# Kernel tuning notes

Hardware: AMD Instinct MI355X
Metric: run time of the kernel (lower is better)

## Reference

```python
import math
import jax, jax.numpy as jnp
from jax import lax

D_MODEL = 1024
BATCH = 8
SEQ = 2048
DEPTH = 4
DEC_BATCH = 128
DEC_SEQ = 8

N_MIXERS = 2
N_HGRN = (DEPTH + 1) // 2
N_RWKV = DEPTH // 2
MIX_W = D_MODEL
HG_HEADS = 8
HG_DK = MIX_W // HG_HEADS
HG_DV = MIX_W // HG_HEADS
HG_CHUNK = 64
RW_N = 64
RW_HEADS = MIX_W // RW_N
RW_DECAY_LORA = 64
RW_ICL_LORA = 64
RW_VRES_LORA = 32
RW_LNX_EPS = 64e-5
MEM_LEN = 256
X_HEADS = 4
X_DH = 128
CROSS_W = X_HEADS * X_DH
BRANCH_W = MIX_W + CROSS_W
IN_COLS = 3 * MIX_W + CROSS_W + BRANCH_W
NORM_EPS = 1e-6
LOG_FLOOR = 1e-30


F32 = jnp.float32


def rmsnorm(x, g):
    xf = x.astype(F32)
    xf = xf * lax.rsqrt(jnp.mean(xf * xf, axis=-1, keepdims=True) + NORM_EPS)
    return (xf * g.astype(F32)).astype(x.dtype)


def memory_kv(mem, g, w):
    kv = rmsnorm(mem, g) @ w
    k, v = jnp.split(kv, 2, axis=-1)
    B, M = mem.shape[0], mem.shape[1]
    return k.reshape(B, M, X_HEADS, X_DH), v.reshape(B, M, X_HEADS, X_DH)


def cross_attend(q, mk, mv):
    B, T = q.shape[0], q.shape[1]
    q = q.reshape(B, T, X_HEADS, X_DH)
    s = jnp.einsum('bthd,bmhd->bhtm', q, mk.astype(q.dtype)).astype(F32) * (X_DH ** -0.5)
    p = jax.nn.softmax(s, axis=-1).astype(q.dtype)
    o = jnp.einsum('bhtm,bmhd->bthd', p, mv.astype(q.dtype))
    return o.reshape(B, T, CROSS_W)


def hgrn2_scan(q, k, v, logf, s0):
    B, T, H, DK = q.shape
    C = math.gcd(T, HG_CHUNK)
    n = T // C

    def to_chunks(a):
        return a.reshape(B, n, C, H, a.shape[-1]).transpose(1, 0, 3, 2, 4)

    causal = jnp.tril(jnp.ones((C, C), dtype=bool))[:, :, None]

    def step(S, inp):
        qc, kc, vc, gc = inp
        b = jnp.cumsum(gc, axis=2)
        diff = b[:, :, :, None, :] - b[:, :, None, :, :]
        decay = jnp.where(causal, jnp.exp(jnp.where(causal, diff, 0.0)), 0.0)
        att = jnp.einsum('bhtsd,bhsd->bhts', qc[:, :, :, None, :] * decay, kc)
        o = jnp.einsum('bhts,bhse->bhte', att, vc) + jnp.einsum('bhtd,bhde->bhte', qc * jnp.exp(b), S)
        b_last = b[:, :, -1:, :]
        S = jnp.exp(b_last[:, :, 0, :])[..., None] * S + jnp.einsum('bhsd,bhse->bhde', kc * jnp.exp(b_last - b), vc)
        return S, o

    S, o = lax.scan(step, s0, (to_chunks(q), to_chunks(k), to_chunks(v), to_chunks(logf)))
    o = o.transpose(1, 0, 3, 2, 4).reshape(B, T, H, v.shape[-1])
    return o, S


def hgrn2_mixer(h, w_in_l, lb, onorm_g, s0):
    B, T, _ = h.shape
    proj = h @ w_in_l
    qz = proj[..., :MIX_W].astype(F32)
    fz = proj[..., MIX_W:2 * MIX_W].astype(F32)
    iv = proj[..., 2 * MIX_W:3 * MIX_W].astype(F32)
    rest = proj[..., 3 * MIX_W:]
    q = jax.nn.silu(qz)
    f = lb + (1.0 - lb) * jax.nn.sigmoid(fz)
    logf = jnp.log(jnp.maximum(f, LOG_FLOOR))
    k = (1.0 - lb) * jax.nn.sigmoid(-fz)
    hd = lambda t: t.reshape(B, T, HG_HEADS, -1)
    o, S = hgrn2_scan(hd(q), hd(k), hd(iv), hd(logf), s0.astype(F32))
    o = rmsnorm(o, onorm_g)
    return o.reshape(B, T, MIX_W).astype(h.dtype), rest, S.astype(s0.dtype)


def rwkv7_scan(r, w, k, v, a, b, s0):
    def step(S, inp):
        r_t, w_t, k_t, v_t, a_t, b_t = inp
        sa = jnp.einsum('bhij,bhj->bhi', S, a_t)
        S = S * w_t[:, :, None, :] + sa[..., None] * b_t[:, :, None, :] + v_t[..., None] * k_t[:, :, None, :]
        y = jnp.einsum('bhij,bhj->bhi', S, r_t)
        return S, y

    tm = lambda t: t.transpose(1, 0, 2, 3)
    S, y = lax.scan(step, s0, (tm(r), tm(w), tm(k), tm(v), tm(a), tm(b)))
    return tm(y), S


def rwkv7_mixer(h, prev, w_in_l, j, p, v_first, s0):
    B, T, D = h.shape
    h_prev = jnp.concatenate([prev[:, None, :].astype(h.dtype), h[:, :-1]], axis=1)
    dx = h_prev - h
    mu = p['rw_mu'][j].astype(h.dtype)
    xr = h + dx * mu[0]
    xw = h + dx * mu[1]
    xk = h + dx * mu[2]
    xv = h + dx * mu[3]
    xa = h + dx * mu[4]
    r = (xr @ w_in_l[:, :MIX_W]).astype(F32)
    k = (xk @ w_in_l[:, MIX_W:2 * MIX_W]).astype(F32)
    v = (xv @ w_in_l[:, 2 * MIX_W:3 * MIX_W]).astype(F32)
    rest = h @ w_in_l[:, 3 * MIX_W:]
    w = -jax.nn.softplus(-(p['rw_w0'][j] + jnp.tanh(xw @ p['rw_w1'][j]) @ p['rw_w2'][j]).astype(F32)) - 0.5
    decay = jnp.exp(-jnp.exp(w))
    if v_first is None:
        v_first = v
    else:
        m = j - 1
        v = v + (v_first - v) * jax.nn.sigmoid((p['rw_v0'][m] + (xv @ p['rw_v1'][m]) @ p['rw_v2'][m]).astype(F32))
    a = jax.nn.sigmoid((p['rw_a0'][j] + (xa @ p['rw_a1'][j]) @ p['rw_a2'][j]).astype(F32))
    hd = lambda t: t.reshape(B, T, RW_HEADS, RW_N)
    kk = hd(k * p['rw_kk'][j].astype(F32))
    kk = kk / jnp.maximum(jnp.sqrt(jnp.sum(kk * kk, axis=-1, keepdims=True)), 1e-12)
    k = k * (1.0 + (a - 1.0) * p['rw_ka'][j].astype(F32))
    rh, kh, vh = hd(r), hd(k), hd(v)
    y, S = rwkv7_scan(rh, hd(decay), kh, vh, -kk, kk * hd(a), s0.astype(F32))
    mean = jnp.mean(y, axis=-1, keepdims=True)
    var = jnp.mean(jnp.square(y - mean), axis=-1, keepdims=True)
    y = ((y - mean) * lax.rsqrt(var + RW_LNX_EPS)).reshape(B, T, D)
    y = y * p['rw_lnx_g'][j].astype(F32) + p['rw_lnx_b'][j].astype(F32)
    bonus = jnp.sum(rh * kh * p['rw_rk'][j].astype(F32), axis=-1, keepdims=True) * vh
    y = y + bonus.reshape(B, T, D)
    return y.astype(h.dtype), rest, S.astype(s0.dtype), h[:, -1], v_first


def trunk(x, mem_k, mem_v, s_hgrn, s_rwkv, s_shift, p):
    lbs = jax.nn.softmax(p['hg_lb'].astype(F32), axis=0)
    lbs = jnp.cumsum(lbs, axis=0) - lbs[0]
    new_h, new_r, new_s = [], [], []
    v_first = None
    for i in range(DEPTH):
        h = rmsnorm(x, p['norm_g'][i])
        j = i // N_MIXERS
        if i % N_MIXERS == 0:
            mix, rest, S = hgrn2_mixer(h, p['w_in'][i], lbs[j], p['hg_onorm_g'][j], s_hgrn[j])
            new_h.append(S)
        else:
            mix, rest, S, last, v_first = rwkv7_mixer(h, s_shift[j], p['w_in'][i], j, p, v_first, s_rwkv[j])
            new_r.append(S)
            new_s.append(last.astype(s_shift.dtype))
        xq = rest[..., :CROSS_W]
        gate = rest[..., CROSS_W:]
        xo = cross_attend(xq, mem_k[i], mem_v[i])
        branch = jnp.concatenate([mix, xo], axis=-1) * jax.nn.silu(gate)
        x = x + branch @ p['w_out'][i]
    y = rmsnorm(x, p['final_g'])
    return y, jnp.stack(new_h), jnp.stack(new_r), jnp.stack(new_s)


def setup_inputs(seed: int = 0) -> dict:
    key = jax.random.key(seed)
    ks = iter(jax.random.split(key, 40))
    nrm = lambda shape, scale: jax.random.normal(next(ks), shape, F32) * scale
    uni = lambda shape, lo, hi: jax.random.uniform(next(ks), shape, F32, lo, hi)
    return {
        'x_prompt': nrm((BATCH, SEQ, D_MODEL), 1.0),
        'x_sample': nrm((DEC_BATCH, DEC_SEQ, D_MODEL), 1.0),
        'mem_prompt': nrm((BATCH, MEM_LEN, D_MODEL), 1.0),
        'state_hgrn': nrm((N_HGRN, DEC_BATCH, HG_HEADS, HG_DK, HG_DV), 0.5),
        'state_rwkv': nrm((N_RWKV, DEC_BATCH, RW_HEADS, RW_N, RW_N), 0.3),
        'state_shift': nrm((N_RWKV, DEC_BATCH, D_MODEL), 1.0),
        'cache_mem_k': nrm((DEPTH, DEC_BATCH, MEM_LEN, X_HEADS, X_DH), 1.0),
        'cache_mem_v': nrm((DEPTH, DEC_BATCH, MEM_LEN, X_HEADS, X_DH), 1.0),
        'norm_g': 1.0 + nrm((DEPTH, D_MODEL), 0.02),
        'w_in': nrm((DEPTH, D_MODEL, IN_COLS), D_MODEL ** -0.5),
        'w_out': nrm((DEPTH, BRANCH_W, D_MODEL), BRANCH_W ** -0.5),
        'mem_norm_g': 1.0 + nrm((DEPTH, D_MODEL), 0.02),
        'w_mem_kv': nrm((DEPTH, D_MODEL, 2 * CROSS_W), D_MODEL ** -0.5),
        'hg_lb': nrm((N_HGRN, MIX_W), 0.1),
        'hg_onorm_g': 1.0 + nrm((N_HGRN, HG_DV), 0.02),
        'rw_mu': uni((N_RWKV, 5, D_MODEL), 0.0, 1.0),
        'rw_w0': uni((N_RWKV, D_MODEL), -4.0, 0.0),
        'rw_w1': nrm((N_RWKV, D_MODEL, RW_DECAY_LORA), D_MODEL ** -0.5),
        'rw_w2': nrm((N_RWKV, RW_DECAY_LORA, D_MODEL), 0.5 * RW_DECAY_LORA ** -0.5),
        'rw_a0': nrm((N_RWKV, D_MODEL), 0.1),
        'rw_a1': nrm((N_RWKV, D_MODEL, RW_ICL_LORA), D_MODEL ** -0.5),
        'rw_a2': nrm((N_RWKV, RW_ICL_LORA, D_MODEL), 0.5 * RW_ICL_LORA ** -0.5),
        'rw_v0': nrm((N_RWKV - 1, D_MODEL), 0.1),
        'rw_v1': nrm((N_RWKV - 1, D_MODEL, RW_VRES_LORA), D_MODEL ** -0.5),
        'rw_v2': nrm((N_RWKV - 1, RW_VRES_LORA, D_MODEL), 0.5 * RW_VRES_LORA ** -0.5),
        'rw_kk': 0.85 + nrm((N_RWKV, D_MODEL), 0.02),
        'rw_ka': 1.0 + nrm((N_RWKV, D_MODEL), 0.02),
        'rw_rk': nrm((N_RWKV, RW_HEADS, RW_N), 0.1),
        'rw_lnx_g': 1.0 + nrm((N_RWKV, D_MODEL), 0.02),
        'rw_lnx_b': nrm((N_RWKV, D_MODEL), 0.02),
        'final_g': 1.0 + nrm((D_MODEL,), 0.02),
    }


def reference(x_prompt, x_sample, mem_prompt, state_hgrn, state_rwkv, state_shift, cache_mem_k, cache_mem_v,
              norm_g, w_in, w_out, mem_norm_g, w_mem_kv, hg_lb, hg_onorm_g, rw_mu, rw_w0, rw_w1, rw_w2,
              rw_a0, rw_a1, rw_a2, rw_v0, rw_v1, rw_v2, rw_kk, rw_ka, rw_rk, rw_lnx_g, rw_lnx_b, final_g):
    p = dict(norm_g=norm_g, w_in=w_in, w_out=w_out, hg_lb=hg_lb, hg_onorm_g=hg_onorm_g, rw_mu=rw_mu,
             rw_w0=rw_w0, rw_w1=rw_w1, rw_w2=rw_w2, rw_a0=rw_a0, rw_a1=rw_a1, rw_a2=rw_a2,
             rw_v0=rw_v0, rw_v1=rw_v1, rw_v2=rw_v2, rw_kk=rw_kk, rw_ka=rw_ka, rw_rk=rw_rk,
             rw_lnx_g=rw_lnx_g, rw_lnx_b=rw_lnx_b, final_g=final_g)
    mk, mv = [], []
    for i in range(DEPTH):
        k_i, v_i = memory_kv(mem_prompt, mem_norm_g[i], w_mem_kv[i])
        mk.append(k_i)
        mv.append(v_i)
    mem_k_p = jnp.stack(mk)
    mem_v_p = jnp.stack(mv)
    B = x_prompt.shape[0]
    dt = x_prompt.dtype
    z_h = jnp.zeros((N_HGRN, B, HG_HEADS, HG_DK, HG_DV), dt)
    z_r = jnp.zeros((N_RWKV, B, RW_HEADS, RW_N, RW_N), dt)
    z_s = jnp.zeros((N_RWKV, B, D_MODEL), dt)
    y_prompt, sh_p, sr_p, ss_p = trunk(x_prompt, mem_k_p, mem_v_p, z_h, z_r, z_s, p)
    y_sample, sh_s, sr_s, ss_s = trunk(x_sample, cache_mem_k, cache_mem_v, state_hgrn, state_rwkv, state_shift, p)
    return (y_prompt, y_sample, sh_p, sr_p, ss_p, mem_k_p, mem_v_p, sh_s, sr_s, ss_s)
```

## Files before the change

kernel.hip:

```cpp
#include <hip/hip_runtime.h>
#include <hip/hip_cooperative_groups.h>
#include <cstdio>
#include <cstdint>
namespace cg = cooperative_groups;

#ifndef COOP
#define COOP 1
#endif
#ifndef PROBE_SUB
#define PROBE_SUB 0
#endif
#ifndef PROBE_MASK
#define PROBE_MASK 0u
#endif

typedef unsigned short bfr;
typedef short bf16x8 __attribute__((ext_vector_type(8)));
typedef short bf16x4 __attribute__((ext_vector_type(4)));
typedef float f32x4 __attribute__((ext_vector_type(4)));
typedef unsigned u32x2 __attribute__((ext_vector_type(2)));
typedef unsigned u32x4 __attribute__((ext_vector_type(4)));

constexpr int NTOK = 17408, NPR = 16384, DM = 1024, INC = 5120, BRW = 1536;
constexpr int LDS_BYTES = 139264;
constexpr size_t O_YP = 0, O_SHP = 17825792, O_SRP = 19922944, O_SSP = 20971520, O_MK = 20987904, O_MV = 25182208,
                 O_SHS = 29376512, O_SRS = 62930944, O_SSS = 79708160;
constexpr size_t WS_CTRL = 0;
constexpr size_t WS_WTIN = 4096;
constexpr size_t WTIN_L = (size_t)5888 * 1024;
constexpr size_t WS_WTOUT = WS_WTIN + 4 * WTIN_L * 2;
constexpr size_t WS_WTMEM = WS_WTOUT + (size_t)4 * 1024 * 1536 * 2;
constexpr size_t WS_W2T = WS_WTMEM + (size_t)4 * 1024 * 1024 * 2;
constexpr size_t WS_MEMN = WS_W2T + (size_t)2 * 3072 * 256 * 2;
constexpr size_t WS_XRES = WS_MEMN + (size_t)4 * 2048 * 1024 * 2;
constexpr size_t HA_SZ = (size_t)NTOK * 1024;
constexpr size_t WS_HA = WS_XRES + (size_t)NTOK * 1024 * 4;
constexpr size_t WS_PROJ = WS_HA + 6 * HA_SZ * 2;
constexpr size_t WS_ALORA = WS_PROJ + (size_t)NTOK * INC * 2;
constexpr size_t WS_LUP = WS_ALORA + (size_t)NTOK * 256 * 2;
constexpr size_t WS_VFIRST = WS_LUP + (size_t)NTOK * 3072 * 2;
constexpr size_t WS_BRANCH = WS_VFIRST + HA_SZ * 2;
constexpr size_t WS_PART = WS_BRANCH + (size_t)NTOK * BRW * 2;
constexpr size_t WS_END = WS_PART + (size_t)5 * 1024 * 1024 * 4;

struct Params {
  const float* in[31];
  float* out;
  char* ws;
  int ph_lo, ph_hi;
};
enum { I_XP = 0, I_XS, I_MEM, I_SH, I_SR, I_SS, I_CK, I_CV, I_NG, I_WIN, I_WOUT, I_MNG, I_WMEM, I_LB, I_ONG, I_MU, I_W0, I_W1, I_W2,
       I_A0, I_A1, I_A2, I_V0, I_V1, I_V2, I_KK, I_KA, I_RK, I_LG, I_LBI, I_FG };

__device__ __forceinline__ unsigned cvt_pk(float lo, float hi) { unsigned r; asm("v_cvt_pk_bf16_f32 %0, %1, %2" : "=v"(r) : "v"(lo), "v"(hi)); return r; }
__device__ __forceinline__ bfr f2bf(float f) { return (bfr)(cvt_pk(f, 0.f) & 0xffff); }
__device__ __forceinline__ float bf2f(unsigned h) { return __uint_as_float(h << 16); }
__device__ __forceinline__ float bflo(unsigned w) { return __uint_as_float(w << 16); }
__device__ __forceinline__ float bfhi(unsigned w) { return __uint_as_float(w & 0xffff0000u); }
__device__ __forceinline__ float frcp(float x) { return __builtin_amdgcn_rcpf(x); }
__device__ __forceinline__ float sigmoidf_(float x) { return frcp(1.f + __expf(-x)); }
template <int CTRL> __device__ __forceinline__ float dppf(float x) {
  return __builtin_bit_cast(float, __builtin_amdgcn_update_dpp(0, __builtin_bit_cast(int, x), CTRL, 0xf, 0xf, true));
}
__device__ __forceinline__ float wave_sum(float v) {
  v += dppf<0xB1>(v); v += dppf<0x4E>(v); v += dppf<0x141>(v); v += dppf<0x140>(v);
  const int iv = __builtin_bit_cast(int, v);
  float r = __builtin_bit_cast(float, __builtin_amdgcn_readlane(iv, 0));
  r += __builtin_bit_cast(float, __builtin_amdgcn_readlane(iv, 16));
  r += __builtin_bit_cast(float, __builtin_amdgcn_readlane(iv, 32));
  r += __builtin_bit_cast(float, __builtin_amdgcn_readlane(iv, 48));
  return r;
}
__device__ __forceinline__ float bperm(float v, int srclane) { return __builtin_bit_cast(float, __builtin_amdgcn_ds_bpermute(srclane << 2, __builtin_bit_cast(int, v))); }
__device__ __forceinline__ float sum8(float v) {
  v += dppf<0xB1>(v);
  v += dppf<0x4E>(v);
  v += dppf<0x141>(v);
  return v;
}
__device__ __forceinline__ const float* pin(const Params& p, int i) { asm volatile("" : "+s"(i)); return p.in[i]; }
__device__ __forceinline__ const float* xin_row(const Params& p, int g) {
  return g < NPR ? pin(p, I_XP) + (size_t)g * DM : pin(p, I_XS) + (size_t)(g - NPR) * DM;
}

__device__ __forceinline__ int tidx() { int t = threadIdx.x; asm volatile("" : "+v"(t)); return t; }
__device__ __forceinline__ int bidx() { int b = blockIdx.x; asm volatile("" : "+s"(b)); return b; }
__device__ __forceinline__ int wperm(int n) { const int c = n & 31; return (n & ~31) + ((c >> 2) & 1) * 16 + (c >> 3) * 4 + (c & 3); }

__device__ __forceinline__ void transpose_job(const float* __restrict__ src, int Ks, int Ns, bfr* __restrict__ dst, int ldd, int rot) {
  extern __shared__ __attribute__((aligned(16))) char smem[];
  bfr* T = (bfr*)smem;
  const int tid = tidx();
  const int tn = Ns >> 6, ntile = (Ks >> 6) * tn;
  const int G = gridDim.x;
  for (int tile = (bidx() + rot) % G; tile < ntile; tile += G) {
    const int k0 = (tile / tn) << 6, n0 = (tile % tn) << 6;
    const int kl = tid >> 3, nc = (tid & 7) << 3;
    const float* s = src + (size_t)(k0 + kl) * Ns + n0 + nc;
    const float4 a = *(const float4*)s, b = *(const float4*)(s + 4);
    __syncthreads();
    T[(nc + 0) * 72 + kl] = f2bf(a.x); T[(nc + 1) * 72 + kl] = f2bf(a.y); T[(nc + 2) * 72 + kl] = f2bf(a.z); T[(nc + 3) * 72 + kl] = f2bf(a.w);
    T[(nc + 4) * 72 + kl] = f2bf(b.x); T[(nc + 5) * 72 + kl] = f2bf(b.y); T[(nc + 6) * 72 + kl] = f2bf(b.z); T[(nc + 7) * 72 + kl] = f2bf(b.w);
    __syncthreads();
    const int nl = tid >> 3, kc = (tid & 7) << 3;
    const u32x4 v = *(const u32x4*)(T + nl * 72 + kc);
    *(u32x4*)(dst + (size_t)wperm(n0 + nl) * ldd + k0 + kc) = v;
  }
}

__device__ __forceinline__ void prologue(const Params& p) {
  const int tid = tidx(), wid = tid >> 6, lane = tid & 63;
  const int G = gridDim.x;
  char* ws = p.ws;
  int rot = 0;
  for (int l = 0; l < 4; ++l) {
    transpose_job(pin(p, I_WIN) + (size_t)l * DM * INC, DM, INC, (bfr*)(ws + WS_WTIN) + l * WTIN_L, DM, rot); rot = (rot + G - (1280 % G)) % G;
    transpose_job(pin(p, I_WOUT) + (size_t)l * BRW * DM, BRW, DM, (bfr*)(ws + WS_WTOUT) + (size_t)l * DM * BRW, BRW, rot); rot = (rot + G - (384 % G)) % G;
    transpose_job(pin(p, I_WMEM) + (size_t)l * DM * DM, DM, DM, (bfr*)(ws + WS_WTMEM) + (size_t)l * DM * DM, DM, rot); rot = (rot + G - (256 % G)) % G;
  }
  const int gt = bidx() * 512 + tid, nth = G * 512;
  for (int j = 0; j < 2; ++j) {
    bfr* dst = (bfr*)(ws + WS_WTIN) + (size_t)(2 * j + 1) * WTIN_L + (size_t)5120 * 1024;
    const float* w1 = pin(p, I_W1) + (size_t)j * 1024 * 64;
    const float* a1 = pin(p, I_A1) + (size_t)j * 1024 * 64;
    const float* v1 = pin(p, I_V1);
    for (int it = gt; it < 768 * 128; it += nth) {
      const int n = it % 768, kc = it / 768;
      const int seg = n >> 8, c = n & 255;
      float v[8];
#pragma unroll
      for (int e = 0; e < 8; ++e) {
        const int k = kc * 8 + e;
        float x = 0.f;
        if (seg == 0) { if (c < 64) x = w1[k * 64 + c]; }
        else if (seg == 1) { if (c < 64) x = a1[k * 64 + c]; }
        else { if (j == 1 && c < 32) x = v1[k * 32 + c]; }
        v[e] = x;
      }
      u32x4 o; o.x = cvt_pk(v[0], v[1]); o.y = cvt_pk(v[2], v[3]); o.z = cvt_pk(v[4], v[5]); o.w = cvt_pk(v[6], v[7]);
      *(u32x4*)(dst + (size_t)wperm(n) * 1024 + kc * 8) = o;
    }
    bfr* d2 = (bfr*)(ws + WS_W2T) + (size_t)j * 3072 * 256;
    const float* w2 = pin(p, I_W2) + (size_t)j * 64 * 1024;
    const float* a2 = pin(p, I_A2) + (size_t)j * 64 * 1024;
    const float* v2 = pin(p, I_V2);
    for (int it = gt; it < 3072 * 32; it += nth) {
      const int n = it % 3072, kc = it / 3072;
      const int seg = n >> 10, c = n & 1023;
      float v[8];
#pragma unroll
      for (int e = 0; e < 8; ++e) {
        const int k = kc * 8 + e;
        float x = 0.f;
        if (seg == 0) { if (k < 64) x = w2[k * 1024 + c]; }
        else if (seg == 1) { if (k >= 64 && k < 128) x = a2[(k - 64) * 1024 + c]; }
        else { if (j == 1 && k >= 128 && k < 160) x = v2[(k - 128) * 1024 + c]; }
        v[e] = x;
      }
      u32x4 o; o.x = cvt_pk(v[0], v[1]); o.y = cvt_pk(v[2], v[3]); o.z = cvt_pk(v[4], v[5]); o.w = cvt_pk(v[6], v[7]);
      *(u32x4*)(d2 + (size_t)wperm(n) * 256 + kc * 8) = o;
    }
  }
  const int gw = bidx() * 8 + wid, nw = G * 8;
  for (int row = gw; row < 2048 + NTOK; row += nw) {
    const bool ismem = row < 2048;
    const float* src = ismem ? pin(p, I_MEM) + (size_t)row * DM : xin_row(p, row - 2048);
    float4 x[4]; float ss = 0.f;
#pragma unroll
    for (int i = 0; i < 4; ++i) { x[i] = *(const float4*)(src + lane * 4 + i * 256); ss += x[i].x * x[i].x + x[i].y * x[i].y + x[i].z * x[i].z + x[i].w * x[i].w; }
    ss = wave_sum(ss);
    const float rs = rsqrtf(ss * (1.f / 1024.f) + 1e-6f);
    if (ismem) {
      for (int l = 0; l < 4; ++l) {
        bfr* dst = (bfr*)(ws + WS_MEMN) + ((size_t)l * 2048 + row) * DM;
#pragma unroll
        for (int i = 0; i < 4; ++i) {
          const float4 g = *(const float4*)(pin(p, I_MNG) + l * DM + lane * 4 + i * 256);
          u32x2 o; o.x = cvt_pk(x[i].x * rs * g.x, x[i].y * rs * g.y); o.y = cvt_pk(x[i].z * rs * g.z, x[i].w * rs * g.w);
          *(u32x2*)(dst + lane * 4 + i * 256) = o;
        }
      }
    } else {
      float* xr = (float*)(ws + WS_XRES) + (size_t)(row - 2048) * DM;
#pragma unroll
      for (int i = 0; i < 4; ++i) *(float4*)(xr + lane * 4 + i * 256) = x[i];
      bfr* dst = (bfr*)(ws + WS_HA) + (size_t)(row - 2048) * DM;
#pragma unroll
      for (int i = 0; i < 4; ++i) {
        const float4 g = *(const float4*)(pin(p, I_NG) + lane * 4 + i * 256);
        u32x2 o; o.x = cvt_pk(x[i].x * rs * g.x, x[i].y * rs * g.y); o.y = cvt_pk(x[i].z * rs * g.z, x[i].w * rs * g.w);
        *(u32x2*)(dst + lane * 4 + i * 256) = o;
      }
    }
  }
}

__device__ __forceinline__ void load_xrow(const Params& p, const int g, const int lane, float4 (&x)[4]) {
  const float* s = (const float*)(p.ws + WS_XRES) + (size_t)g * DM;
#pragma unroll
  for (int i = 0; i < 4; ++i) x[i] = *(const float4*)(s + lane * 4 + i * 256);
  if (g >= NPR) {
#pragma unroll
    for (int k = 0; k < 5; ++k) {
      const float* q = (const float*)(p.ws + WS_PART) + ((size_t)k * 1024 + (g - NPR)) * DM;
#pragma unroll
      for (int i = 0; i < 4; ++i) { const float4 t = *(const float4*)(q + lane * 4 + i * 256); x[i].x += t.x; x[i].y += t.y; x[i].z += t.z; x[i].w += t.w; }
    }
  }
}
__device__ __forceinline__ void prep_phase(const Params& p, int l) {
  const int tid = tidx(), wid = tid >> 6, lane = tid & 63;
  const bool rw = (l & 1);
  const int j = l >> 1;
  const float* xres = (const float*)(p.ws + WS_XRES);
  bfr* hA = (bfr*)(p.ws + WS_HA);
  const float* ng = pin(p, I_NG) + l * DM;
  const float* mu = pin(p, I_MU) + (size_t)j * 5 * DM;
  const int gw = bidx() * 8 + wid, nw = gridDim.x * 8;
  for (int task = gw; task < NPR / 4 + 128; task += nw) {
    const int g0 = task < NPR / 4 ? task * 4 : NPR + (task - NPR / 4) * 8;
    const int nrows = task < NPR / 4 ? 4 : 8;
    float hp[16];
    if (rw) {
      const bool smp = g0 >= NPR;
      const int t0 = smp ? ((g0 - NPR) & 7) : (g0 & 2047);
      if (t0 == 0) {
        if (smp) {
          const float* s = pin(p, I_SS) + ((size_t)j * 128 + ((g0 - NPR) >> 3)) * DM;
#pragma unroll
          for (int i = 0; i < 4; ++i) { const float4 v = *(const float4*)(s + lane * 4 + i * 256); hp[i * 4] = v.x; hp[i * 4 + 1] = v.y; hp[i * 4 + 2] = v.z; hp[i * 4 + 3] = v.w; }
        } else {
#pragma unroll
          for (int i = 0; i < 16; ++i) hp[i] = 0.f;
        }
      } else {
        float4 x[4]; float ss = 0.f;
        load_xrow(p, g0 - 1, lane, x);
#pragma unroll
        for (int i = 0; i < 4; ++i) ss += x[i].x * x[i].x + x[i].y * x[i].y + x[i].z * x[i].z + x[i].w * x[i].w;
        ss = wave_sum(ss);
        const float rs = rsqrtf(ss * (1.f / 1024.f) + 1e-6f);
#pragma unroll
        for (int i = 0; i < 4; ++i) {
          const float4 g = *(const float4*)(ng + lane * 4 + i * 256);
          hp[i * 4] = x[i].x * rs * g.x; hp[i * 4 + 1] = x[i].y * rs * g.y; hp[i * 4 + 2] = x[i].z * rs * g.z; hp[i * 4 + 3] = x[i].w * rs * g.w;
        }
      }
    }
    for (int r = 0; r < nrows; ++r) {
      const int g = g0 + r;
      float4 x[4]; float ss = 0.f;
      load_xrow(p, g, lane, x);
      if (g >= NPR) {
        float* xw = (float*)(p.ws + WS_XRES) + (size_t)g * DM;
#pragma unroll
        for (int i = 0; i < 4; ++i) *(float4*)(xw + lane * 4 + i * 256) = x[i];
      }
#pragma unroll
      for (int i = 0; i < 4; ++i) ss += x[i].x * x[i].x + x[i].y * x[i].y + x[i].z * x[i].z + x[i].w * x[i].w;
      ss = wave_sum(ss);
      const float rs = rsqrtf(ss * (1.f / 1024.f) + 1e-6f);
      float h[16];
#pragma unroll
      for (int i = 0; i < 4; ++i) {
        const float4 gg = *(const float4*)(ng + lane * 4 + i * 256);
        h[i * 4] = x[i].x * rs * gg.x; h[i * 4 + 1] = x[i].y * rs * gg.y; h[i * 4 + 2] = x[i].z * rs * gg.z; h[i * 4 + 3] = x[i].w * rs * gg.w;
        u32x2 o; o.x = cvt_pk(h[i * 4], h[i * 4 + 1]); o.y = cvt_pk(h[i * 4 + 2], h[i * 4 + 3]);
        *(u32x2*)(hA + (size_t)g * DM + lane * 4 + i * 256) = o;
      }
      if (rw) {
#pragma unroll
        for (int m = 0; m < 5; ++m) {
          bfr* dst = hA + (size_t)(1 + m) * HA_SZ + (size_t)g * DM;
#pragma unroll
          for (int i = 0; i < 4; ++i) {
            const float4 mm = *(const float4*)(mu + m * DM + lane * 4 + i * 256);
            const float a0 = h[i * 4] + (hp[i * 4] - h[i * 4]) * mm.x, a1 = h[i * 4 + 1] + (hp[i * 4 + 1] - h[i * 4 + 1]) * mm.y;
            const float a2 = h[i * 4 + 2] + (hp[i * 4 + 2] - h[i * 4 + 2]) * mm.z, a3 = h[i * 4 + 3] + (hp[i * 4 + 3] - h[i * 4 + 3]) * mm.w;
            u32x2 o; o.x = cvt_pk(a0, a1); o.y = cvt_pk(a2, a3);
            *(u32x2*)(dst + lane * 4 + i * 256) = o;
          }
        }
        const bool smp = g >= NPR;
        const int t = smp ? ((g - NPR) & 7) : (g & 2047);
        if (t == (smp ? 7 : 2047)) {
          float* o = p.out + (smp ? O_SSS + ((size_t)j * 128 + ((g - NPR) >> 3)) * DM : O_SSP + ((size_t)j * 8 + (g >> 11)) * DM);
#pragma unroll
          for (int i = 0; i < 4; ++i) *(float4*)(o + lane * 4 + i * 256) = make_float4(h[i * 4], h[i * 4 + 1], h[i * 4 + 2], h[i * 4 + 3]);
        }
#pragma unroll
        for (int i = 0; i < 16; ++i) hp[i] = h[i];
      }
    }
  }
}

__device__ __forceinline__ void final_phase(const Params& p) {
  const int tid = tidx(), wid = tid >> 6, lane = tid & 63;
  const float* xres = (const float*)(p.ws + WS_XRES);
  const float* fg = pin(p, I_FG);
  const int gw = bidx() * 8 + wid, nw = gridDim.x * 8;
  for (int g = gw; g < NTOK; g += nw) {
    float4 x[4]; float ss = 0.f;
    load_xrow(p, g, lane, x);
#pragma unroll
    for (int i = 0; i < 4; ++i) ss += x[i].x * x[i].x + x[i].y * x[i].y + x[i].z * x[i].z + x[i].w * x[i].w;
    ss = wave_sum(ss);
    const float rs = rsqrtf(ss * (1.f / 1024.f) + 1e-6f);
    float* o = p.out + O_YP + (size_t)g * DM;
#pragma unroll
    for (int i = 0; i < 4; ++i) {
      const float4 gg = *(const float4*)(fg + lane * 4 + i * 256);
      *(float4*)(o + lane * 4 + i * 256) = make_float4(x[i].x * rs * gg.x, x[i].y * rs * gg.y, x[i].z * rs * gg.z, x[i].w * rs * gg.w);
    }
  }
}

constexpr int BM = 256, BK = 64, HALF = 128, HT = HALF * BK;
__device__ __forceinline__ int lds_byte(int r, int c) {
  int st = (r >> 4) * 2 + (c >> 5), rr = r & 15, cc = c & 31, ob = rr * 64 + cc * 2;
  return st * 1024 + (ob ^ (((ob >> 9) & 1) << 5));
}
__device__ __forceinline__ void stage_rc(int b, int& R, int& C) {
  int st = b / 1024, sb = b % 1024, swz = sb ^ (((sb >> 9) & 1) << 5);
  R = (st >> 1) * 16 + swz / 64; C = (st & 1) * 32 + (swz % 64) / 2;
}

enum { EM_PROJ = 0, EM_G1R, EM_MEM, EM_LUP, EM_OUT, EM_OUTA };

__device__ __forceinline__ void epilogue(const Params& p, const int mode, const int l, const f32x4 (&acc)[2][2][4][2],
                                         const int pm, const int pn, const int wr, const int wc, const int fr, const int fq) {
  const int j = (l & 255) >> 1;
#pragma unroll
  for (int ai = 0; ai < 2; ++ai)
#pragma unroll
    for (int m = 0; m < 4; ++m) {
      const int row = pm * BM + ai * HALF + wr * 64 + m * 16 + fr;
#pragma unroll
      for (int bj = 0; bj < 2; ++bj)
#pragma unroll
        for (int n = 0; n < 2; ++n) {
          const int col = pn * BM + bj * HALF + wc * 32 + fq * 8 + n * 4;
          const f32x4 v = acc[ai][bj][m][n];
          if (mode == EM_PROJ || (mode == EM_G1R && pn < 20)) {
            if (n == 0) {
              const f32x4 v1 = acc[ai][bj][m][1];
// ... 360 lines not shown
          }
          if (fr == 15) *(f32x4*)(dec + dkp) = (f32x4){P[0], P[1], P[2], P[3]};
          const int kpos = (wid >> 1) * 32 + fq * 8 + (wid & 1) * 4;
          u32x2 o; o.x = cvt_pk(qt[0], qt[1]); o.y = cvt_pk(qt[2], qt[3]);
          *(u32x2*)(Qs + fr * 136 + kpos) = o;
          o.x = cvt_pk(kh[0], kh[1]); o.y = cvt_pk(kh[2], kh[3]);
          *(u32x2*)(Kh + fr * 136 + kpos) = o;
          { const unsigned k01 = cvt_pk(kt[0], kt[1]), k23 = cvt_pk(kt[2], kt[3]);
            Kt[(dkp + 0) * 16 + fr] = (bfr)(k01 & 0xffff); Kt[(dkp + 1) * 16 + fr] = (bfr)(k01 >> 16);
            Kt[(dkp + 2) * 16 + fr] = (bfr)(k23 & 0xffff); Kt[(dkp + 3) * 16 + fr] = (bfr)(k23 >> 16); }
          const int vt = tid >> 5, dv4 = (tid & 31) << 2;
          const bool vv = (sb + vt) < T;
          const unsigned vx = vv ? raw[u].v.x : 0u, vy = vv ? raw[u].v.y : 0u;
          Vt[(dv4 + 0) * 16 + vt] = (bfr)(vx & 0xffff); Vt[(dv4 + 1) * 16 + vt] = (bfr)(vx >> 16);
          Vt[(dv4 + 2) * 16 + vt] = (bfr)(vy & 0xffff); Vt[(dv4 + 3) * 16 + vt] = (bfr)(vy >> 16);
          gsave[s] = raw[u].g;
          hg_load(raw[u], proj, g0, T, i + 4, h, wid, fr, fq, tid);
        }
        __syncthreads();
        if (i > 0) {
          const float* redp = redb + (s ^ 1) * 128;
          float tot = 0.f;
#pragma unroll
          for (int w = 0; w < 8; ++w) tot += redp[fr * 8 + w];
          const float rs = rsqrtf(tot * (1.f / 128.f) + 1e-6f);
          const int tk = (i - 1) * 16 + fr;
          if (tk < T) {
            const u32x2 gw = gsave[s ^ 1];
            const float gg[4] = {bflo(gw.x), bfhi(gw.x), bflo(gw.y), bfhi(gw.y)};
            float r[4];
#pragma unroll
            for (int e = 0; e < 4; ++e) r[e] = oprev[e] * rs * og[e] * gg[e] * sigmoidf_(gg[e]);
            u32x2 o; o.x = cvt_pk(r[0], r[1]); o.y = cvt_pk(r[2], r[3]);
            *(u32x2*)(branch + (size_t)(g0 + tk) * BRW + h * 128 + wid * 16 + fq * 4) = o;
          }
        }
        {
          bf16x8 qp[4], kp[4];
#pragma unroll
          for (int uu = 0; uu < 4; ++uu) {
            qp[uu] = *(const bf16x8*)(Qs + fr * 136 + uu * 32 + fq * 8);
            kp[uu] = *(const bf16x8*)(Kh + fr * 136 + uu * 32 + fq * 8);
          }
          f32x4 at = {0.f, 0.f, 0.f, 0.f};
#pragma unroll
          for (int uu = 0; uu < 4; ++uu) at = __builtin_amdgcn_mfma_f32_16x16x32_bf16(kp[uu], qp[uu], at, 0, 0, 0);
#pragma unroll
          for (int e = 0; e < 4; ++e) if (fq * 4 + e > fr) at[e] = 0.f;
          u32x2 aw; aw.x = cvt_pk(at[0], at[1]); aw.y = cvt_pk(at[2], at[3]);
          const bf16x4 a4 = __builtin_bit_cast(bf16x4, aw);
          const bf16x4 vf = *(const bf16x4*)(Vt + (wid * 16 + fr) * 16 + fq * 4);
          const bf16x8 vf8 = {vf[0], vf[1], vf[2], vf[3], 0, 0, 0, 0}, a8 = {a4[0], a4[1], a4[2], a4[3], 0, 0, 0, 0};
          f32x4 oacc = __builtin_amdgcn_mfma_f32_16x16x32_bf16(vf8, a8, (f32x4){0.f, 0.f, 0.f, 0.f}, 0, 0, 0);
#pragma unroll
          for (int uu = 0; uu < 4; ++uu) {
            u32x4 w; w.x = cvt_pk(S[2 * uu][0], S[2 * uu][1]); w.y = cvt_pk(S[2 * uu][2], S[2 * uu][3]);
            w.z = cvt_pk(S[2 * uu + 1][0], S[2 * uu + 1][1]); w.w = cvt_pk(S[2 * uu + 1][2], S[2 * uu + 1][3]);
            oacc = __builtin_amdgcn_mfma_f32_16x16x32_bf16(__builtin_bit_cast(bf16x8, w), qp[uu], oacc, 0, 0, 0);
          }
#pragma unroll
          for (int kt = 0; kt < 8; ++kt) {
            const f32x4 d = *(const f32x4*)(dec + kt * 16 + fq * 4);
            const bf16x4 kf = *(const bf16x4*)(Kt + (kt * 16 + fr) * 16 + fq * 4);
            const bf16x8 kf8 = {kf[0], kf[1], kf[2], kf[3], 0, 0, 0, 0};
            S[kt] = __builtin_amdgcn_mfma_f32_16x16x32_bf16(kf8, vf8, S[kt] * d, 0, 0, 0);
          }
          float ss = oacc[0] * oacc[0] + oacc[1] * oacc[1] + oacc[2] * oacc[2] + oacc[3] * oacc[3];
          ss += bperm(ss, lane ^ 16); ss += bperm(ss, lane ^ 32);
          if (fq == 0) red[fr * 8 + wid] = ss;
          oprev = oacc;
        }
      }
    }
  }
  __syncthreads();
  {
    const int i = nsub - 1, s = i & 1;
    const float* redp = redb + s * 128;
    float tot = 0.f;
#pragma unroll
    for (int w = 0; w < 8; ++w) tot += redp[fr * 8 + w];
    const float rs = rsqrtf(tot * (1.f / 128.f) + 1e-6f);
    const int tk = i * 16 + fr;
    if (tk < T) {
      const u32x2 gw = gsave[s];
      const float gg[4] = {bflo(gw.x), bfhi(gw.x), bflo(gw.y), bfhi(gw.y)};
      float r[4];
#pragma unroll
      for (int e = 0; e < 4; ++e) r[e] = oprev[e] * rs * og[e] * gg[e] * sigmoidf_(gg[e]);
      u32x2 o; o.x = cvt_pk(r[0], r[1]); o.y = cvt_pk(r[2], r[3]);
      *(u32x2*)(branch + (size_t)(g0 + tk) * BRW + h * 128 + wid * 16 + fq * 4) = o;
    }
  }
  float* so = p.out + (smp ? O_SHS + (((size_t)j * 128 + b) * 8 + h) * 16384 : O_SHP + (((size_t)j * 8 + b) * 8 + h) * 16384);
#pragma unroll
  for (int kt = 0; kt < 8; ++kt)
#pragma unroll
    for (int e = 0; e < 4; ++e) so[(kt * 16 + fq * 4 + e) * 128 + wid * 16 + fr] = S[kt][e];
  __syncthreads();
}

#define LDS_BARRIER() do { asm volatile("s_waitcnt lgkmcnt(0)" ::: "memory"); __builtin_amdgcn_s_barrier(); asm volatile("" ::: "memory"); } while (0)
typedef float f32x2 __attribute__((ext_vector_type(2)));
struct RwRaw { u32x2 r, k, v, gt, ew, a, vg, vf; };
constexpr int RW_SET = 7 * 1024;
struct RwCtx {
  const bfr* proj; const bfr* lup; const bfr* vfsrc; bfr* vdst; bfr* branch;
  int vgoff, vfld;
  int g0, T, tsl, cq4, C4;
  f32x4 kkw, kaw, rkw, lng, lnb;
};
__device__ __forceinline__ float sum16(float v) {
  v += dppf<0xB1>(v); v += dppf<0x4E>(v); v += dppf<0x141>(v); v += dppf<0x140>(v);
  return v;
}
__device__ __forceinline__ f32x4 unpk4(const u32x2 w) { return (f32x4){bflo(w.x), bfhi(w.x), bflo(w.y), bfhi(w.y)}; }
__device__ __forceinline__ void rw_load(RwRaw& raw, const RwCtx& c, const int tile) {
  int tok = tile * 16 + c.tsl; tok = tok < c.T ? tok : c.T - 1;
  const size_t g = (size_t)(c.g0 + tok);
  const bfr* pr = c.proj + g * INC + c.C4;
  raw.r = *(const u32x2*)pr; raw.k = *(const u32x2*)(pr + 1024); raw.v = *(const u32x2*)(pr + 2048); raw.gt = *(const u32x2*)(pr + 3584);
  const bfr* pl = c.lup + g * 3072 + c.C4;
  raw.ew = *(const u32x2*)pl; raw.a = *(const u32x2*)(pl + 1024); raw.vg = *(const u32x2*)(pl + c.vgoff);
  raw.vf = *(const u32x2*)(c.vfsrc + g * c.vfld + c.C4);
}
__device__ __forceinline__ void rw_prep(const RwRaw& raw, f32x4& bon, f32x4& gt, float* __restrict__ L, const RwCtx& c, const int tile) {
  int tok = tile * 16 + c.tsl; tok = tok < c.T ? tok : c.T - 1;
  const int tt = tok & 15;
  const size_t g = (size_t)(c.g0 + tok);
  const f32x4 r = unpk4(raw.r), k = unpk4(raw.k), ew = unpk4(raw.ew), a = unpk4(raw.a);
  f32x4 v = unpk4(raw.v);
  *(u32x2*)(c.vdst + g * DM + c.C4) = raw.v;
  v = v + (unpk4(raw.vf) - v) * unpk4(raw.vg);
  f32x4 dcy; dcy[0] = __expf(ew[0]); dcy[1] = __expf(ew[1]); dcy[2] = __expf(ew[2]); dcy[3] = __expf(ew[3]);
  f32x4 kk = k * c.kkw;
  const float n2 = sum16((kk[0] * kk[0] + kk[1] * kk[1]) + (kk[2] * kk[2] + kk[3] * kk[3]));
  const float inv = __builtin_amdgcn_rsqf(fmaxf(n2, 1e-24f));
  kk = kk * inv;
  const f32x4 k2 = k * (1.f + (a - 1.f) * c.kaw);
  const f32x4 rk = r * k2 * c.rkw;
  const float sb = sum16((rk[0] + rk[1]) + (rk[2] + rk[3]));
  bon = v * sb;
  gt = unpk4(raw.gt);
  const int o = tt * 64 + c.cq4;
  *(f32x4*)(L + 0 * 1024 + o) = r; *(f32x4*)(L + 1 * 1024 + o) = dcy; *(f32x4*)(L + 2 * 1024 + o) = k2; *(f32x4*)(L + 3 * 1024 + o) = v;
  *(f32x4*)(L + 4 * 1024 + o) = -kk; *(f32x4*)(L + 5 * 1024 + o) = kk * a;
}
__device__ __forceinline__ void rw_post(const f32x4 bon, const f32x4 gt, const float* __restrict__ L, const RwCtx& c, const int tile) {
  int tok = tile * 16 + c.tsl; tok = tok < c.T ? tok : c.T - 1;
  const int tt = tok & 15;
  const size_t g = (size_t)(c.g0 + tok);
  const f32x4 y = *(const f32x4*)(L + 6 * 1024 + tt * 64 + c.cq4);
  const float mean = sum16((y[0] + y[1]) + (y[2] + y[3])) * (1.f / 64.f);
  const f32x4 d = y - mean;
  const float var = sum16((d[0] * d[0] + d[1] * d[1]) + (d[2] * d[2] + d[3] * d[3])) * (1.f / 64.f);
  f32x4 o = d * rsqrtf(var + 64e-5f) * c.lng + c.lnb + bon;
  o[0] *= gt[0] * sigmoidf_(gt[0]); o[1] *= gt[1] * sigmoidf_(gt[1]); o[2] *= gt[2] * sigmoidf_(gt[2]); o[3] *= gt[3] * sigmoidf_(gt[3]);
  u32x2 w; w.x = cvt_pk(o[0], o[1]); w.y = cvt_pk(o[2], o[3]);
  *(u32x2*)(c.branch + g * BRW + c.C4) = w;
}
struct RwVec { f32x4 r0, r1, w0, w1, k0, k1, a0, a1, b0, b1; float v; };
__device__ __forceinline__ void rw_ldvec(RwVec& x, const float* __restrict__ L, const int t, const int row, const int c0) {
  x.r0 = *(const f32x4*)(L + 0 * 1024 + t * 64 + c0); x.r1 = *(const f32x4*)(L + 0 * 1024 + t * 64 + c0 + 4);
  x.w0 = *(const f32x4*)(L + 1 * 1024 + t * 64 + c0); x.w1 = *(const f32x4*)(L + 1 * 1024 + t * 64 + c0 + 4);
  x.k0 = *(const f32x4*)(L + 2 * 1024 + t * 64 + c0); x.k1 = *(const f32x4*)(L + 2 * 1024 + t * 64 + c0 + 4);
  x.v = L[3 * 1024 + t * 64 + row];
  x.a0 = *(const f32x4*)(L + 4 * 1024 + t * 64 + c0); x.a1 = *(const f32x4*)(L + 4 * 1024 + t * 64 + c0 + 4);
  x.b0 = *(const f32x4*)(L + 5 * 1024 + t * 64 + c0); x.b1 = *(const f32x4*)(L + 5 * 1024 + t * 64 + c0 + 4);
}
template <int NST>
__device__ __forceinline__ void rw_scan(f32x2 (&S)[4], float* __restrict__ L, const int row, const int c0, const int cg) {
  RwVec cur, nxt;
  rw_ldvec(cur, L, 0, row, c0);
  float ys0 = 0.f, ys1 = 0.f;
#pragma unroll
  for (int t = 0; t < NST; ++t) {
    if (t + 1 < NST) rw_ldvec(nxt, L, t + 1, row, c0);
    const f32x2 av[4] = {{cur.a0[0], cur.a0[1]}, {cur.a0[2], cur.a0[3]}, {cur.a1[0], cur.a1[1]}, {cur.a1[2], cur.a1[3]}};
    const f32x2 wv[4] = {{cur.w0[0], cur.w0[1]}, {cur.w0[2], cur.w0[3]}, {cur.w1[0], cur.w1[1]}, {cur.w1[2], cur.w1[3]}};
    const f32x2 bv[4] = {{cur.b0[0], cur.b0[1]}, {cur.b0[2], cur.b0[3]}, {cur.b1[0], cur.b1[1]}, {cur.b1[2], cur.b1[3]}};
    const f32x2 kv[4] = {{cur.k0[0], cur.k0[1]}, {cur.k0[2], cur.k0[3]}, {cur.k1[0], cur.k1[1]}, {cur.k1[2], cur.k1[3]}};
    const f32x2 rv[4] = {{cur.r0[0], cur.r0[1]}, {cur.r0[2], cur.r0[3]}, {cur.r1[0], cur.r1[1]}, {cur.r1[2], cur.r1[3]}};
    const f32x2 vi2 = {cur.v, cur.v};
    f32x2 pa = S[0] * av[0] + S[1] * av[1];
    const f32x2 pb = S[2] * av[2] + S[3] * av[3];
    f32x2 n[4];
#pragma unroll
    for (int q = 0; q < 4; ++q) n[q] = S[q] * wv[q] + vi2 * kv[q];
    pa += pb;
    const float sa = sum8(pa[0] + pa[1]);
    const f32x2 sa2 = {sa, sa};
#pragma unroll
    for (int q = 0; q < 4; ++q) S[q] = sa2 * bv[q] + n[q];
    f32x2 ya = S[0] * rv[0] + S[1] * rv[1];
    const f32x2 yb = S[2] * rv[2] + S[3] * rv[3];
    ya += yb;
    const float y = sum8(ya[0] + ya[1]);
    if (cg == (t & 7)) { if (t < 8) ys0 = y; else ys1 = y; }
    cur = nxt;
  }
  L[6 * 1024 + cg * 64 + row] = ys0;
  if (NST > 8) L[6 * 1024 + (cg + 8) * 64 + row] = ys1;
}

__device__ __forceinline__ void rwkv_unit(const Params& p, const int l, const bool smp, const int b, const int head) {
  extern __shared__ __attribute__((aligned(16))) char smem[];
  float* L0 = (float*)smem;
  float* L1 = L0 + RW_SET;
  RwCtx c;
  const int tid = tidx();
  const int wid = tid >> 6, lane = tid & 63;
  const int j = l >> 1;
  c.proj = (const bfr*)(p.ws + WS_PROJ);
  c.lup = (const bfr*)(p.ws + WS_LUP);
  c.vfsrc = (j == 0) ? c.proj + 2048 : (const bfr*)(p.ws + WS_VFIRST);
  c.vfld = (j == 0) ? INC : DM;
  c.vgoff = (j == 0) ? 1024 : 2048;
  c.vdst = (j == 0) ? (bfr*)(p.ws + WS_VFIRST) : (bfr*)(p.ws + WS_HA + 2 * HA_SZ * 2);
  c.branch = (bfr*)(p.ws + WS_BRANCH);
  c.g0 = smp ? NPR + b * 8 : b * 2048;
  c.T = smp ? 8 : 2048;
  c.tsl = 2 * wid + ((lane >> 4) & 1);
  c.cq4 = (lane & 15) * 4;
  c.C4 = head * 64 + c.cq4;
  const int cg = lane & 7, row = wid * 8 + (lane >> 3), c0 = cg * 8;
  f32x2 S[4];
  if (smp) {
    const float* s0 = pin(p, I_SR) + ((((size_t)j * 128 + b) * 16 + head) * 64 + row) * 64 + c0;
    const float4 a = *(const float4*)s0, bq = *(const float4*)(s0 + 4);
    S[0] = (f32x2){a.x, a.y}; S[1] = (f32x2){a.z, a.w}; S[2] = (f32x2){bq.x, bq.y}; S[3] = (f32x2){bq.z, bq.w};
  } else {
    S[0] = S[1] = S[2] = S[3] = (f32x2){0.f, 0.f};
  }
  c.kkw = *(const f32x4*)(pin(p, I_KK) + j * DM + c.C4); c.kaw = *(const f32x4*)(pin(p, I_KA) + j * DM + c.C4); c.rkw = *(const f32x4*)(pin(p, I_RK) + j * DM + c.C4);
  c.lng = *(const f32x4*)(pin(p, I_LG) + j * DM + c.C4); c.lnb = *(const f32x4*)(pin(p, I_LBI) + j * DM + c.C4);
  RwRaw rawA, rawB;
  f32x4 bonA, bonB, gtA, gtB;
  if (smp) {
    rw_load(rawA, c, 0);
    rw_prep(rawA, bonA, gtA, L0, c, 0);
    LDS_BARRIER();
    rw_scan<8>(S, L0, row, c0, cg);
    LDS_BARRIER();
    rw_post(bonA, gtA, L0, c, 0);
  } else {
    const int ntile = 128;
    rw_load(rawA, c, 0); rw_load(rawB, c, 1);
    rw_prep(rawA, bonA, gtA, L0, c, 0); rw_load(rawA, c, 2);
    LDS_BARRIER();
    rw_scan<16>(S, L0, row, c0, cg); rw_prep(rawB, bonB, gtB, L1, c, 1); rw_load(rawB, c, 3);
    LDS_BARRIER();
    for (int i = 1; i < ntile - 1; i += 2) {
      rw_post(bonA, gtA, L0, c, i - 1); rw_scan<16>(S, L1, row, c0, cg); rw_prep(rawA, bonA, gtA, L0, c, i + 1); rw_load(rawA, c, i + 3);
      LDS_BARRIER();
      rw_post(bonB, gtB, L1, c, i); rw_scan<16>(S, L0, row, c0, cg); rw_prep(rawB, bonB, gtB, L1, c, i + 2); rw_load(rawB, c, i + 4);
      LDS_BARRIER();
    }
    rw_post(bonA, gtA, L0, c, ntile - 2); rw_scan<16>(S, L1, row, c0, cg);
    LDS_BARRIER();
    rw_post(bonB, gtB, L1, c, ntile - 1);
  }
  float* so = p.out + (smp ? O_SRS + ((((size_t)j * 128 + b) * 16 + head) * 64 + row) * 64 + c0 : O_SRP + ((((size_t)j * 8 + b) * 16 + head) * 64 + row) * 64 + c0);
  *(float4*)so = make_float4(S[0][0], S[0][1], S[1][0], S[1][1]); *(float4*)(so + 4) = make_float4(S[2][0], S[2][1], S[3][0], S[3][1]);
  __syncthreads();
}

__device__ __forceinline__ void mix_phase(const Params& p, const int l, const int rep) {
  __shared__ int s_item;
  unsigned* ctr = (unsigned*)(p.ws + WS_CTRL) + l + 4 * rep;
  const bool rw = l & 1;
  const int nP = rw ? 128 : 64, nS = rw ? 2048 : 1024;
  const int nitems = nP + nS + 1024;
  for (;;) {
    __syncthreads();
    if (tidx() == 0) s_item = (int)atomicAdd(ctr, 1u);
    __syncthreads();
    int it = s_item;
    if (rep > 0 && PROBE_SUB == 1) { if (it >= nP) break; }
    if (rep > 0 && PROBE_SUB == 2) { it += nP; if (it >= nP + nS) break; }
    if (rep > 0 && PROBE_SUB == 3) { it += nP + nS; }
    if (it >= nitems) break;
    if (it < nP + nS) {
      const bool smp = it >= nP;
      if (smp) it -= nP;
      if (rw) rwkv_unit(p, l, smp, it >> 4, it & 15); else hgrn_unit(p, l, smp, it >> 3, it & 7);
    } else {
      it -= nP + nS;
      const float* kb; const float* vb; int g0, ntok, head;
      if (it < 512) {
        const int b = it >> 6, blk = it & 15; head = (it >> 4) & 3;
        const size_t off = ((size_t)(l * 8 + b) * 256) * 512 + head * 128;
        kb = p.out + O_MK + off; vb = p.out + O_MV + off; g0 = b * 2048 + blk * 128; ntok = 128;
      } else {
        it -= 512;
        const int b = it >> 2; head = it & 3;
        const size_t off = ((size_t)(l * 128 + b) * 256) * 512 + head * 128;
        kb = pin(p, I_CK) + off; vb = pin(p, I_CV) + off; g0 = NPR + b * 8; ntok = 8;
      }
      xattn_unit(p, kb, vb, g0, ntok, head);
    }
  }
}

__device__ __forceinline__ void grid_barrier(unsigned* bar, const unsigned target) {
  asm volatile("s_waitcnt vmcnt(0)" ::: "memory");
  __syncthreads();
  if (threadIdx.x == 0) {
    __builtin_amdgcn_fence(__ATOMIC_RELEASE, "agent");
    asm volatile("s_waitcnt vmcnt(0)" ::: "memory");
    __hip_atomic_fetch_add(bar, 1u, __ATOMIC_RELAXED, __HIP_MEMORY_SCOPE_AGENT);
    unsigned spins = 0;
    while (__hip_atomic_load(bar, __ATOMIC_RELAXED, __HIP_MEMORY_SCOPE_AGENT) < target && ++spins < (1u << 24)) __builtin_amdgcn_s_sleep(2);
    __builtin_amdgcn_fence(__ATOMIC_ACQUIRE, "agent");
    asm volatile("s_waitcnt vmcnt(0)" ::: "memory");
  }
  __syncthreads();
}
__device__ __forceinline__ void run_phase(const Params& p, const int ph, const int rep) {
  int code;
  switch (ph) {
    case 0: code = 0; break;
    case 1: code = 1 | (0 << 4) | (0 << 8); break;
    case 2: code = 2 | (0 << 8); break;
    case 3: code = 1 | (2 << 4) | (0 << 8); break;
    case 4: code = 3 | (1 << 8); break;
    case 5: code = 1 | (0 << 4) | (1 << 8); break;
    case 6: code = 1 | (1 << 4) | (1 << 8); break;
    case 7: code = 2 | (1 << 8); break;
    case 8: code = 1 | (2 << 4) | (1 << 8); break;
    case 9: code = 3 | (2 << 8); break;
    case 10: code = 1 | (0 << 4) | (2 << 8); break;
    case 11: code = 2 | (2 << 8); break;
    case 12: code = 1 | (2 << 4) | (2 << 8); break;
    case 13: code = 3 | (3 << 8); break;
    case 14: code = 1 | (0 << 4) | (3 << 8); break;
    case 15: code = 1 | (1 << 4) | (3 << 8); break;
    case 16: code = 2 | (3 << 8); break;
    case 17: code = 1 | (2 << 4) | (3 << 8); break;
    default: code = 4; break;
  }
  const int type = code & 15, kind = (code >> 4) & 15, l = code >> 8;
  if (type == 0) prologue(p);
  else if (type == 1) gemm_phase(p, kind, l);
  else if (type == 2) mix_phase(p, l, rep);
  else if (type == 3) prep_phase(p, l);
  else final_phase(p);
}
constexpr int NPHASE = 19;

__global__ void __launch_bounds__(512) mega(Params p) {
  unsigned nbar = 0;
  for (int ph = p.ph_lo; ph <= p.ph_hi; ++ph) {
    const int nrep = ((PROBE_MASK >> ph) & 1u) ? 2 : 1;
    for (int rep = 0; rep < nrep; ++rep) {
      run_phase(p, ph, rep);
      if (ph < p.ph_hi || rep + 1 < nrep) {
        if (p.ph_hi < 0) cg::this_grid().sync();
        ++nbar; grid_barrier((unsigned*)(p.ws + WS_CTRL) + 32, nbar * gridDim.x);
      }
    }
  }
}

extern "C" void kernel_launch(void* const* d_in, const int* in_sizes, int n_in, void* d_out, int out_size, void* d_ws, size_t ws_size,
                              hipStream_t stream) {
  static int grid = 0;
  if (grid == 0) {
    if (n_in != 31 || ws_size < WS_END) { fprintf(stderr, "kernel_launch: unexpected n_in %d / ws %zu (need %zu)\n", n_in, ws_size, (size_t)WS_END); grid = -1; return; }
    int dev = 0, cus = 0, per_cu = 0;
    hipGetDevice(&dev);
    hipDeviceGetAttribute(&cus, hipDeviceAttributeMultiprocessorCount, dev);
    if (hipFuncSetAttribute((const void*)mega, hipFuncAttributeMaxDynamicSharedMemorySize, LDS_BYTES) != hipSuccess) { fprintf(stderr, "hipFuncSetAttribute failed\n"); grid = -1; return; }
    hipOccupancyMaxActiveBlocksPerMultiprocessor(&per_cu, (const void*)mega, 512, LDS_BYTES);
    if (per_cu < 1) { fprintf(stderr, "occupancy query says %d blocks/CU\n", per_cu); per_cu = 1; }
    (void)hipGetLastError();
    grid = cus * per_cu;
  }
  if (grid < 0) return;
  Params p{};
  for (int i = 0; i < 31; ++i) p.in[i] = (const float*)d_in[i];
  p.out = (float*)d_out; p.ws = (char*)d_ws;
  if (hipMemsetAsync((char*)d_ws + WS_CTRL, 0, 4096, stream) != hipSuccess) { fprintf(stderr, "kernel_launch: control-word memset failed\n"); return; }
#if COOP
  p.ph_lo = 0; p.ph_hi = NPHASE - 1;
  void* args[] = {&p};
  hipError_t e = hipLaunchCooperativeKernel((const void*)mega, dim3(grid), dim3(512), args, LDS_BYTES, stream);
  if (e != hipSuccess) fprintf(stderr, "cooperative launch failed: %s (grid %d)\n", hipGetErrorString(e), grid);
#else
  for (int ph = 0; ph < NPHASE; ++ph) {
    p.ph_lo = ph; p.ph_hi = ph;
    hipLaunchKernelGGL(mega, dim3(grid), dim3(512), LDS_BYTES, stream, p);
  }
#endif
}
```

Before: 3.768 ms.

## Replace flat grid barrier with hierarchical per-XCD two-level barrier

```diff
diff --git a/kernel.hip b/kernel.hip
--- a/kernel.hip
+++ b/kernel.hip
@@ -41,7 +41,8 @@
 constexpr size_t WS_VFIRST = WS_LUP + (size_t)NTOK * 3072 * 2;
 constexpr size_t WS_BRANCH = WS_VFIRST + HA_SZ * 2;
 constexpr size_t WS_PART = WS_BRANCH + (size_t)NTOK * BRW * 2;
-constexpr size_t WS_END = WS_PART + (size_t)5 * 1024 * 1024 * 4;
+constexpr size_t WS_XBAR = WS_PART + (size_t)5 * 1024 * 1024 * 4;
+constexpr size_t WS_END = WS_XBAR + 16384;
 
 struct Params {
   const float* in[31];
@@ -1008,17 +1009,57 @@
   }
 }
 
-__device__ __forceinline__ void grid_barrier(unsigned* bar, const unsigned target) {
+#define XB_TMO      128
+#define XB_XCNT(j)  (256  + 64 * (j))
+#define XB_XSUB(j)  (1280 + 64 * (j))
+#define XB_XGEN(j)  (2304 + 64 * (j))
+#define XB_TOP      3328
+#define XB_TOPGEN   3392
+#define XB_SPIN_CAP (1u << 18)
+#define XB_LAS __attribute__((address_space(3)))
+__device__ __forceinline__ unsigned xb_ld(unsigned* p)              { return __hip_atomic_load(p, __ATOMIC_RELAXED, __HIP_MEMORY_SCOPE_AGENT); }
+__device__ __forceinline__ unsigned xb_add(unsigned* p, unsigned v) { return __hip_atomic_fetch_add(p, v, __ATOMIC_RELAXED, __HIP_MEMORY_SCOPE_AGENT); }
+__device__ __forceinline__ unsigned xb_xcc_id() { return (unsigned)__builtin_amdgcn_s_getreg((3 << 11) | 20) & 0xFu; }
+#define XB_SPIN(cond, bar) do { unsigned _sp = 0; while (cond) { __builtin_amdgcn_s_sleep(1); \
+    if ((++_sp & 255u) == 0u) { if (xb_ld(&(bar)[XB_TMO])) break; if (_sp > XB_SPIN_CAP) { atomicAdd(&(bar)[XB_TMO], 1u); break; } } } } while (0)
+__device__ __forceinline__ void xcd_barrier_complete(unsigned* bar, unsigned x, unsigned& nloc, unsigned& nx) {
+  const unsigned G = gridDim.x;
+  unsigned sum, cnt, mine, sp = 0u;
+  for (;;) {
+    sum = 0u; cnt = 0u; mine = 0u;
+#pragma unroll
+    for (unsigned j = 0; j < 16; ++j) { const unsigned c = xb_ld(&bar[XB_XCNT(j)]); sum += c; cnt += (c > 0u) ? 1u : 0u; mine = (j == x) ? c : mine; }
+    if (sum == G) break;
+    __builtin_amdgcn_s_sleep(1);
+    if ((++sp & 255u) == 0u) { if (xb_ld(&bar[XB_TMO])) break; if (sp > XB_SPIN_CAP) { atomicAdd(&bar[XB_TMO], 1u); break; } }
+  }
+  nloc = mine > 0u ? mine : 1u; nx = cnt > 0u ? cnt : 1u;
+}
+__device__ __forceinline__ void grid_barrier(unsigned* bar, volatile XB_LAS unsigned* st) {
   asm volatile("s_waitcnt vmcnt(0)" ::: "memory");
   __syncthreads();
   if (threadIdx.x == 0) {
-    __builtin_amdgcn_fence(__ATOMIC_RELEASE, "agent");
-    asm volatile("s_waitcnt vmcnt(0)" ::: "memory");
-    __hip_atomic_fetch_add(bar, 1u, __ATOMIC_RELAXED, __HIP_MEMORY_SCOPE_AGENT);
-    unsigned spins = 0;
-    while (__hip_atomic_load(bar, __ATOMIC_RELAXED, __HIP_MEMORY_SCOPE_AGENT) < target && ++spins < (1u << 24)) __builtin_amdgcn_s_sleep(2);
-    __builtin_amdgcn_fence(__ATOMIC_ACQUIRE, "agent");
-    asm volatile("s_waitcnt vmcnt(0)" ::: "memory");
+    const unsigned x = xb_xcc_id();
+    __builtin_amdgcn_s_waitcnt(0);
+    unsigned nloc = st[0], nx = st[1];
+    if (nloc == 0u) { xcd_barrier_complete(bar, x, nloc, nx); st[0] = nloc; st[1] = nx; }
+    const unsigned old = xb_add(&bar[XB_XSUB(x)], 1u);
+    const unsigned gen = old / nloc;
+    if (old + 1u == (gen + 1u) * nloc) {
+      __builtin_amdgcn_fence(__ATOMIC_RELEASE, "agent");
+      asm volatile("s_waitcnt vmcnt(0)" ::: "memory");
+      const unsigned og = xb_add(&bar[XB_TOP], 1u);
+      const unsigned tg = og / nx;
+      if (og + 1u == (tg + 1u) * nx) xb_add(&bar[XB_TOPGEN], 1u);
+      else XB_SPIN(xb_ld(&bar[XB_TOPGEN]) == tg, bar);
+      __builtin_amdgcn_fence(__ATOMIC_ACQUIRE, "agent");
+      xb_add(&bar[XB_XGEN(x)], 1u);
+      asm volatile("s_waitcnt vmcnt(0)" ::: "memory");
+    } else {
+      XB_SPIN(xb_ld(&bar[XB_XGEN(x)]) == gen, bar);
+      __builtin_amdgcn_fence(__ATOMIC_ACQUIRE, "agent");
+      asm volatile("s_waitcnt vmcnt(0)" ::: "memory");
+    }
   }
   __syncthreads();
 }
@@ -1055,14 +1096,19 @@
 constexpr int NPHASE = 19;
 
 __global__ void __launch_bounds__(512) mega(Params p) {
-  unsigned nbar = 0;
+  __shared__ uint4 xb_words;
+  if (threadIdx.x == 0) {
+    xb_words = make_uint4(0u, 0u, 0u, 0u);
+    (void)xb_add(&((unsigned*)(p.ws + WS_XBAR))[XB_XCNT(xb_xcc_id())], 1u);
+  }
+  __syncthreads();
   for (int ph = p.ph_lo; ph <= p.ph_hi; ++ph) {
     const int nrep = ((PROBE_MASK >> ph) & 1u) ? 2 : 1;
     for (int rep = 0; rep < nrep; ++rep) {
       run_phase(p, ph, rep);
       if (ph < p.ph_hi || rep + 1 < nrep) {
         if (p.ph_hi < 0) cg::this_grid().sync();
-        ++nbar; grid_barrier((unsigned*)(p.ws + WS_CTRL) + 32, nbar * gridDim.x);
+        grid_barrier((unsigned*)(p.ws + WS_XBAR), (volatile XB_LAS unsigned*)&xb_words);
       }
     }
   }
@@ -1086,6 +1132,7 @@
   Params p{};
   for (int i = 0; i < 31; ++i) p.in[i] = (const float*)d_in[i];
   p.out = (float*)d_out; p.ws = (char*)d_ws;
+  if (hipMemsetAsync((char*)d_ws + WS_XBAR, 0, 16384, stream) != hipSuccess) { fprintf(stderr, "kernel_launch: barrier-word memset failed\n"); return; }
   if (hipMemsetAsync((char*)d_ws + WS_CTRL, 0, 4096, stream) != hipSuccess) { fprintf(stderr, "kernel_launch: control-word memset failed\n"); return; }
 #if COOP
   p.ph_lo = 0; p.ph_hi = NPHASE - 1;
```

Result: faster. 3.612 ms (-4.1%).
